# Performance work log

Hardware: AMD Instinct MI355X
Metric: run time of the kernel (lower is better)

## Reference

```python
"""One inference step of a hybrid decoder trunk with parallel head groups (Hymba-style).

Each layer: RMSNorm -> ONE combined input projection whose columns are split between
  (A) a short gated convolution group (LFM2 style): y = B * conv3(C * xt), depthwise width-3 causal conv
  (B) an mLSTM matrix-memory group (xLSTM style), exponential input gate, sigmoid forget gate,
      running-max stabiliser, chunkwise-parallel form that is exactly the per-token recurrence
-> per-group RMSNorm (per-head for mLSTM, then sigmoid output gate) -> concat -> ONE output projection
-> residual add -> RMSNorm -> SwiGLU FFN -> residual add.  Final RMSNorm after the stack.

Inputs:
  x_prompt (BATCH, SEQ, D_MODEL), x_sample (DEC_BATCH, DEC_SEQ, D_MODEL)
  state_conv    (DEPTH, DEC_BATCH, CONV_W-1, D_CONV)   last 2 conv-input rows C*xt
  state_mlstm_C (DEPTH, DEC_BATCH, ML_HEADS, ML_DK, ML_DV)  stabilised matrix memory
  state_mlstm_n (DEPTH, DEC_BATCH, ML_HEADS, ML_DK)         stabilised normaliser
  state_mlstm_m (DEPTH, DEC_BATCH, ML_HEADS)                running-max stabiliser
  followed by the weights (shared by both request groups).
Output tuple:
  (y_prompt (BATCH, SEQ, D_MODEL), y_sample (DEC_BATCH, DEC_SEQ, D_MODEL),
   p_conv (DEPTH, BATCH, CONV_W-1, D_CONV), p_C (DEPTH, BATCH, H, DK, DV),
   p_n (DEPTH, BATCH, H, DK), p_m (DEPTH, BATCH, H),
   s_conv (DEPTH, DEC_BATCH, CONV_W-1, D_CONV), s_C (DEPTH, DEC_BATCH, H, DK, DV),
   s_n (DEPTH, DEC_BATCH, H, DK), s_m (DEPTH, DEC_BATCH, H))
"""
import math
import jax, jax.numpy as jnp
from jax import lax

D_MODEL = 2048
BATCH = 4
SEQ = 2048
DEPTH = 1
DEC_BATCH = 128
DEC_SEQ = 8

D_MIX = D_MODEL
D_CONV = D_MIX // 2
CONV_W = 3
ML_HEADS = 4
ML_DV = (D_MIX // 2) // ML_HEADS
ML_DK = ML_DV // 2
ML_CHUNK = 64
D_FF = ((8 * D_MODEL + 3 * 256 - 1) // (3 * 256)) * 256
EPS = 1e-6

_SPLITS = (D_CONV, D_CONV, D_CONV,
           ML_HEADS * ML_DK, ML_HEADS * ML_DK, ML_HEADS * ML_DV, ML_HEADS * ML_DV,
           ML_HEADS, ML_HEADS)
N_IN = sum(_SPLITS)
_SPLIT_IDX = [sum(_SPLITS[: i + 1]) for i in range(len(_SPLITS) - 1)]


def _rmsnorm(x, g):
    xf = x.astype(jnp.float32)
    xf = xf * lax.rsqrt(jnp.mean(xf * xf, axis=-1, keepdims=True) + EPS)
    return xf.astype(x.dtype) * g


def _mlstm_chunked(q, k, v, li, lf, C0, n0, m0):
    """Stabilised mLSTM, chunkwise form equal to the per-token recurrence.
    q,k: (B,S,H,DK)  v: (B,S,H,DV)  li: input-gate preact (B,S,H)  lf: log forget (B,S,H)
    C0: (B,H,DK,DV)  n0: (B,H,DK)  m0: (B,H). Returns h (B,S,H,DV) and final (C,n,m)."""
    Bsz, S, H, DK = q.shape
    DV = v.shape[-1]
    L = math.gcd(S, ML_CHUNK)
    nc = S // L

    def to_chunks(a):
        a = a.reshape((Bsz, nc, L) + a.shape[2:])
        return jnp.moveaxis(a, (1, 2), (0, 3))

    causal = jnp.tril(jnp.ones((L, L), dtype=bool))

    def step(carry, inp):
        C, n, m = carry
        qc, kc, vc, lic, lfc = inp
        b = jnp.cumsum(lfc, axis=-1)
        dmat = b[..., :, None] - b[..., None, :] + lic[..., None, :]
        dmat = jnp.where(causal, dmat, -jnp.inf)
        inter = b + m[..., None]
        m_t = jnp.maximum(inter, jnp.max(dmat, axis=-1))
        w = jnp.exp(dmat - m_t[..., None])
        a_inter = jnp.exp(inter - m_t)
        s = jnp.einsum('bhtd,bhsd->bhts', qc, kc) * w
        num = a_inter[..., None] * jnp.einsum('bhtd,bhde->bhte', qc, C) + jnp.einsum('bhts,bhse->bhte', s, vc)
        den = a_inter * jnp.einsum('bhtd,bhd->bht', qc, n) + jnp.sum(s, axis=-1)
        h = num / jnp.maximum(jnp.abs(den), jnp.exp(-m_t))[..., None]
        bL = b[..., -1]
        g = bL[..., None] - b + lic
        m_new = jnp.maximum(bL + m, jnp.max(g, axis=-1))
        wk = jnp.exp(g - m_new[..., None])
        sc = jnp.exp(bL + m - m_new)
        C_new = sc[..., None, None] * C + jnp.einsum('bhsd,bhse->bhde', kc * wk[..., None], vc)
        n_new = sc[..., None] * n + jnp.einsum('bhs,bhsd->bhd', wk, kc)
        return (C_new, n_new, m_new), h

    xs = (to_chunks(q), to_chunks(k), to_chunks(v), to_chunks(li), to_chunks(lf))
    (C1, n1, m1), hs = lax.scan(step, (C0, n0, m0), xs)
    h = jnp.moveaxis(hs, (0, 3), (1, 2)).reshape(Bsz, S, H, DV)
    return h, C1, n1, m1


def _layer(x, conv_buf, C0, n0, m0, n1g, w_in, b_i, b_f, conv_w, conv_g, ml_g, w_out,
           n2g, wg, wu, wd):
    Bsz, S, _ = x.shape
    xn = _rmsnorm(x, n1g)
    z = xn @ w_in
    bg, cg, xt, q, k, v, o, ig, fg = jnp.split(z, _SPLIT_IDX, axis=-1)
    u = cg * xt
    pad = jnp.concatenate([conv_buf.astype(u.dtype), u], axis=1)
    conv = sum(pad[:, j:j + S] * conv_w[j] for j in range(CONV_W))
    new_buf = pad[:, -(CONV_W - 1):].astype(jnp.float32)
    y_conv = _rmsnorm(bg * conv, conv_g)
    f32 = jnp.float32
    qh = q.reshape(Bsz, S, ML_HEADS, ML_DK).astype(f32) * (ML_DK ** -0.5)
    kh = k.reshape(Bsz, S, ML_HEADS, ML_DK).astype(f32)
    vh = v.reshape(Bsz, S, ML_HEADS, ML_DV).astype(f32)
    li = (ig + b_i).astype(f32)
    lf = jax.nn.log_sigmoid((fg + b_f).astype(f32))
    h, C1, n1, m1 = _mlstm_chunked(qh, kh, vh, li, lf,
                                   C0.astype(f32), n0.astype(f32), m0.astype(f32))
    h = _rmsnorm(h.astype(x.dtype), ml_g.reshape(ML_HEADS, ML_DV)).reshape(Bsz, S, ML_HEADS * ML_DV)
    y_ml = jax.nn.sigmoid(o) * h
    x = x + jnp.concatenate([y_conv, y_ml], axis=-1) @ w_out
    hn = _rmsnorm(x, n2g)
    x = x + (jax.nn.silu(hn @ wg) * (hn @ wu)) @ wd
    return x, new_buf, C1, n1, m1


def setup_inputs(seed: int = 0) -> dict:
    key = jax.random.key(seed)
    ks = jax.random.split(key, 24)
    nrm = jax.random.normal
    f32 = jnp.float32
    return {
        "x_prompt": nrm(ks[0], (BATCH, SEQ, D_MODEL), f32),
        "x_sample": nrm(ks[1], (DEC_BATCH, DEC_SEQ, D_MODEL), f32),
        "state_conv": nrm(ks[2], (DEPTH, DEC_BATCH, CONV_W - 1, D_CONV), f32),
        "state_mlstm_C": 0.3 * nrm(ks[3], (DEPTH, DEC_BATCH, ML_HEADS, ML_DK, ML_DV), f32),
        "state_mlstm_n": 0.5 * nrm(ks[4], (DEPTH, DEC_BATCH, ML_HEADS, ML_DK), f32),
        "state_mlstm_m": 0.5 * nrm(ks[5], (DEPTH, DEC_BATCH, ML_HEADS), f32),
        "norm1_g": 1.0 + 0.02 * nrm(ks[6], (DEPTH, D_MODEL), f32),
        "w_in": nrm(ks[7], (DEPTH, D_MODEL, N_IN), f32) * D_MODEL ** -0.5,
        "b_igate": -2.0 + 0.1 * nrm(ks[8], (DEPTH, ML_HEADS), f32),
        "b_fgate": jnp.linspace(3.0, 6.0, ML_HEADS, dtype=f32)[None] + 0.1 * nrm(ks[9], (DEPTH, ML_HEADS), f32),
        "conv_w": nrm(ks[10], (DEPTH, CONV_W, D_CONV), f32) * CONV_W ** -0.5,
        "conv_out_g": 1.0 + 0.02 * nrm(ks[11], (DEPTH, D_CONV), f32),
        "mlstm_out_g": 1.0 + 0.02 * nrm(ks[12], (DEPTH, ML_HEADS * ML_DV), f32),
        "w_out": nrm(ks[13], (DEPTH, D_MIX, D_MODEL), f32) * D_MIX ** -0.5,
        "norm2_g": 1.0 + 0.02 * nrm(ks[14], (DEPTH, D_MODEL), f32),
        "w_ffn_gate": nrm(ks[15], (DEPTH, D_MODEL, D_FF), f32) * D_MODEL ** -0.5,
        "w_ffn_up": nrm(ks[16], (DEPTH, D_MODEL, D_FF), f32) * D_MODEL ** -0.5,
        "w_ffn_down": nrm(ks[17], (DEPTH, D_FF, D_MODEL), f32) * D_FF ** -0.5,
        "final_norm_g": 1.0 + 0.02 * nrm(ks[18], (D_MODEL,), f32),
    }


def reference(x_prompt, x_sample, state_conv, state_mlstm_C, state_mlstm_n, state_mlstm_m,
              norm1_g, w_in, b_igate, b_fgate, conv_w, conv_out_g, mlstm_out_g, w_out,
              norm2_g, w_ffn_gate, w_ffn_up, w_ffn_down, final_norm_g):
    hp, hs = x_prompt, x_sample
    bp = x_prompt.shape[0]
    p_conv, p_C, p_n, p_m = [], [], [], []
    s_conv, s_C, s_n, s_m = [], [], [], []
    for l in range(DEPTH):
        params = (norm1_g[l], w_in[l], b_igate[l], b_fgate[l], conv_w[l], conv_out_g[l],
                  mlstm_out_g[l], w_out[l], norm2_g[l], w_ffn_gate[l], w_ffn_up[l], w_ffn_down[l])
        zb = jnp.zeros((bp, CONV_W - 1, D_CONV), jnp.float32)
        zC = jnp.zeros((bp, ML_HEADS, ML_DK, ML_DV), jnp.float32)
        zn = jnp.zeros((bp, ML_HEADS, ML_DK), jnp.float32)
        zm = jnp.zeros((bp, ML_HEADS), jnp.float32)
        hp, cb, C1, n1, m1 = _layer(hp, zb, zC, zn, zm, *params)
        p_conv.append(cb); p_C.append(C1); p_n.append(n1); p_m.append(m1)
        hs, cb, C1, n1, m1 = _layer(hs, state_conv[l], state_mlstm_C[l], state_mlstm_n[l],
                                    state_mlstm_m[l], *params)
        s_conv.append(cb); s_C.append(C1); s_n.append(n1); s_m.append(m1)
    y_prompt = _rmsnorm(hp, final_norm_g)
    y_sample = _rmsnorm(hs, final_norm_g)
    return (y_prompt, y_sample,
            jnp.stack(p_conv), jnp.stack(p_C), jnp.stack(p_n), jnp.stack(p_m),
            jnp.stack(s_conv), jnp.stack(s_C), jnp.stack(s_n), jnp.stack(s_m))
```

## Files before the change

kernel.hip:

```cpp
#include <hip/hip_runtime.h>
#include <cstdio>
#include <cstdint>

constexpr int D = 2048, SEQ = 2048, NB = 4, DB = 128, DS = 8;
constexpr int MP = NB * SEQ, MS = DB * DS, M = MP + MS;
constexpr int DC = 1024, NH = 4, DK = 128, DV = 256;
constexpr int NZ = 6144, NIN = 6152, FF = 5632, N3 = 2 * FF;
constexpr float EPS = 1e-6f;
constexpr float QSCALE = 0.08838834764831845f;
constexpr int ZC_BG = 0, ZC_CG = 1024, ZC_XT = 2048, ZC_Q = 3072, ZC_K = 3584, ZC_V = 4096, ZC_O = 5120;
constexpr size_t O_Y = 0, O_PCONV = 18874368, O_PC = 18882560, O_PN = 19406848, O_PM = 19408896,
                 O_SCONV = 19408912, O_SC = 19671056, O_SN = 36448272, O_SM = 36513808, O_END = 36514320;
constexpr size_t MiB = 1u << 20;
constexpr size_t WS_CTL = 0, CTL_ZERO_BYTES = 1 * MiB;
constexpr size_t WS_W1 = 1 * MiB, WS_W2 = 25 * MiB, WS_W3 = 33 * MiB, WS_W4 = 77 * MiB;
constexpr size_t WS_A = 99 * MiB;
constexpr size_t WS_B = 135 * MiB;
constexpr size_t WS_C = 243 * MiB;
constexpr size_t WS_GATES = WS_C + 36 * MiB;
constexpr size_t WS_END = 283 * MiB;
constexpr int CW_TMO = 0, CW_CODE = 1;
constexpr int CW_BAR = 4096;
constexpr int CW_SSQ1 = 65536, CW_SSQ2 = 65536 + 16384;
constexpr int NWAVES = 8;
constexpr int RING_OFF = 0, RING_BYTES = 131072;
constexpr int LDSCTL_OFF = RING_BYTES, MISC_OFF = LDSCTL_OFF + 320;
constexpr int LDS_BYTES = 147456;

namespace pg8 {
#define PG8_LAS __attribute__((address_space(3)))
typedef unsigned short bf16_t;
typedef short bf16x8 __attribute__((ext_vector_type(8)));
typedef float f32x4 __attribute__((ext_vector_type(4)));
typedef unsigned u32x4 __attribute__((ext_vector_type(4)));
constexpr int BM = 256, BK = 64, HALF = 128, HTB = HALF * BK * 2  , STAGE_BYTES = 8 * HTB, NXCD = 8, WGM = 8;

__host__ __device__ __forceinline__ int lds_byte(int r, int c) { const int st = (r >> 4) * 2 + (c >> 5), rr = r & 15, cc = c & 31, ob = rr * 64 + cc * 2; return st * 1024 + (ob ^ (((ob >> 9) & 1) << 5)); }
__host__ __device__ __forceinline__ void stage_rc(int b, int& R, int& C) { const int st = b / 1024, sb = b % 1024, swz = sb ^ (((sb >> 9) & 1) << 5); R = (st >> 1) * 16 + swz / 64; C = (st & 1) * 32 + (swz % 64) / 2; }
__host__ __device__ __forceinline__ int perm32(int rho) { const int n = rho >> 4, i = rho & 15; return 8 * (i >> 2) + 4 * n + (i & 3); }

struct Unit { int pm, pn; };
struct Gemm { const bf16_t* A; const bf16_t* Bt; int M, N, K; };

struct StaticOrder {
    int nM, nN, nwg, G, c;
    __host__ __device__ void init(int M, int N, int G_, int c_) { nM = M / BM; nN = N / BM; nwg = nM * nN; G = G_; c = c_; }
    __host__ __device__ bool next(int i, Unit& u) const {
        const long L = (long)i * G + c; if (L >= nwg) return false;
        int wgid = (int)L; { const int q = nwg / NXCD, r = nwg % NXCD, xcd = wgid % NXCD, off = wgid / NXCD; wgid = (xcd < r ? xcd * (q + 1) : r * (q + 1) + (xcd - r) * q) + off; }
        const int nig = WGM * nN, gid = wgid / nig, fm = gid * WGM, gsz = (nM - fm) < WGM ? (nM - fm) : WGM;
        u.pm = fm + ((wgid % nig) % gsz); u.pn = (wgid % nig) / gsz; return true;
    }
    __device__ __forceinline__ void a_ready(const Unit&) const {}
    __device__ __forceinline__ void done(const Unit&) const {}
};
__device__ __forceinline__ unsigned cvt_pk_bf16(float lo, float hi) { unsigned r; asm volatile("v_cvt_pk_bf16_f32 %0, %1, %2" : "=v"(r) : "v"(lo), "v"(hi)); return r; }
typedef float f32x2 __attribute__((ext_vector_type(2)));
struct EpiZ {
    static constexpr bool PERM = true, AFTER_DRAIN = false;
    bf16_t* O; int ldc;
    __device__ __forceinline__ void operator()(const f32x4 (&acc)[2][2][4][2], const Unit& u, int wr, int wc, int fr, int fq) const {
        const int row0 = u.pm * BM + wr * 64 + fr, col0 = u.pn * BM + wc * 32 + 8 * fq;
#pragma unroll
        for (int ai = 0; ai < 2; ++ai)
#pragma unroll
            for (int m = 0; m < 4; ++m) { bf16_t* rowp = O + (size_t)(row0 + ai * HALF + m * 16) * ldc + col0;
#pragma unroll
                for (int bj = 0; bj < 2; ++bj) { const f32x4 v0 = acc[ai][bj][m][0], v1 = acc[ai][bj][m][1];
                    u32x4 w; w.x = cvt_pk_bf16(v0[0], v0[1]); w.y = cvt_pk_bf16(v0[2], v0[3]); w.z = cvt_pk_bf16(v1[0], v1[1]); w.w = cvt_pk_bf16(v1[2], v1[3]);
                    *(u32x4*)(rowp + bj * HALF) = w; } }
    }
};
struct EpiRes {
    static constexpr bool PERM = true, AFTER_DRAIN = false;
    const float* xp; const float* xs; int rows_p; float* out; bf16_t* X1b; float* ssq;
    __device__ __forceinline__ void operator()(const f32x4 (&acc)[2][2][4][2], const Unit& u, int wr, int wc, int fr, int fq) const {
        const int row0 = u.pm * BM + wr * 64 + fr, col0 = u.pn * BM + wc * 32 + 8 * fq;
#pragma unroll
        for (int ai = 0; ai < 2; ++ai)
#pragma unroll
            for (int m = 0; m < 4; ++m) {
                const int row = row0 + ai * HALF + m * 16;
                const float* xr = (row < rows_p ? xp + (size_t)row * 2048 : xs + (size_t)(row - rows_p) * 2048) + col0;
                float* orow = out + (size_t)row * 2048 + col0; float s = 0.f;
#pragma unroll
                for (int bj = 0; bj < 2; ++bj) {
                    const f32x4 v0 = acc[ai][bj][m][0] + *(const f32x4*)(xr + bj * HALF), v1 = acc[ai][bj][m][1] + *(const f32x4*)(xr + bj * HALF + 4);
                    *(f32x4*)(orow + bj * HALF) = v0; *(f32x4*)(orow + bj * HALF + 4) = v1;
                    s += (v0[0] * v0[0] + v0[1] * v0[1]) + (v0[2] * v0[2] + v0[3] * v0[3]) + (v1[0] * v1[0] + v1[1] * v1[1]) + (v1[2] * v1[2] + v1[3] * v1[3]);
                    if (X1b) { u32x4 w; w.x = cvt_pk_bf16(v0[0], v0[1]); w.y = cvt_pk_bf16(v0[2], v0[3]); w.z = cvt_pk_bf16(v1[0], v1[1]); w.w = cvt_pk_bf16(v1[2], v1[3]);
                        *(u32x4*)(X1b + (size_t)row * 2048 + col0 + bj * HALF) = w; }
                }
                s += __shfl_xor(s, 16); s += __shfl_xor(s, 32);
                if (fq == 0) atomicAdd(ssq + row, s);
                asm volatile("" ::: "memory");
            }
    }
};
struct EpiH {
    static constexpr bool PERM = true, AFTER_DRAIN = false;
    bf16_t* H; const float* ssq;
    __device__ __forceinline__ void operator()(const f32x4 (&acc)[2][2][4][2], const Unit& u, int wr, int wc, int fr, int fq) const {
        const int row0 = u.pm * BM + wr * 64 + fr, col0 = u.pn * HALF + wc * 32 + 8 * fq;
#pragma unroll
        for (int ai = 0; ai < 2; ++ai)
#pragma unroll
            for (int m = 0; m < 4; ++m) {
                const int row = row0 + ai * HALF + m * 16;
// ... 54 lines not shown
        PG8_WAIT_V(2); PG8_BAR;
        PG8_STAGE(PG8_SB(1, 0), cB + kstep, voffB); PG8_STAGE(PG8_SA(1, 0), cA + kstep, voffA); PG8_STAGE(PG8_SB(1, 1), cB + hstep + kstep, voffB);
        PG8_WAIT_V(6); PG8_BAR;
    } else {
        PG8_STAGE(PG8_SB(0, 0), cB, voffB); PG8_STAGE(PG8_SA(0, 0), cA, voffA); PG8_STAGE(PG8_SB(0, 1), cB + hstep, voffB); PG8_STAGE(PG8_SA(0, 1), cA + hstep, voffA);
        if (wr == 1) PG8_BAR;
        PG8_WAIT_V(4); PG8_BAR;
        PG8_STAGE(PG8_SB(1, 0), cB + kstep, voffB); PG8_STAGE(PG8_SA(1, 0), cA + kstep, voffA); PG8_STAGE(PG8_SB(1, 1), cB + hstep + kstep, voffB);
        PG8_WAIT_V(6); PG8_BAR;
    }
    for (;;) {
        const bool has_next = S.next(ui + 1, nxt);
        const char* nA = has_next ? (const char*)g.A + (size_t)nxt.pm * tstep : cA; const char* nB = has_next ? (const char*)g.Bt + (size_t)nxt.pn * tstep : cB;
        for (int t = 0; t < nt; t += 2) {
            const bool last = (t == nt - 2);
            const char* a1 = cA + (size_t)(t + 1) * kstep;
            const char* a2 = last ? nA : cA + (size_t)(t + 2) * kstep; const char* b2 = last ? nB : cB + (size_t)(t + 2) * kstep;
            const char* a3 = a2 + kstep; const char* b3 = b2 + kstep;
            if (last && has_next) S.a_ready(nxt);
            if constexpr (SP2) {
            PG8_LDB(B0, 0, 0); PG8_LDB(B1, 0, 1); PG8_SCHED; PG8_LDA(At, 0, 0); PG8_STAGE(PG8_SA(1, 1), a1 + hstep, voffA);
            PG8_WAIT_V(8); PG8_WAIT_L(0); PG8_BAR; PG8_MMA(0, 0, At, B0); PG8_MMA(0, 1, At, B1); PG8_BAR; PG8_SCHED;
            PG8_LDA(At, 0, 1); PG8_STAGE(PG8_SB(0, 0), b2, voffB); PG8_STAGE(PG8_SB(0, 1), b2 + hstep, voffB); PG8_STAGE(PG8_SA(0, 0), a2, voffA);
            PG8_WAIT_V(8); PG8_WAIT_L(0); PG8_BAR; PG8_MMA(1, 0, At, B0); PG8_MMA(1, 1, At, B1); PG8_BAR; PG8_SCHED;
            PG8_LDB(B0, 1, 0); PG8_LDB(B1, 1, 1); PG8_SCHED; PG8_LDA(At, 1, 0); PG8_STAGE(PG8_SA(0, 1), a2 + hstep, voffA);
            PG8_WAIT_V(8); PG8_WAIT_L(0); PG8_BAR; PG8_MMA(0, 0, At, B0); PG8_MMA(0, 1, At, B1); PG8_BAR; PG8_SCHED;
            PG8_LDA(At, 1, 1); PG8_STAGE(PG8_SB(1, 0), b3, voffB); PG8_STAGE(PG8_SB(1, 1), b3 + hstep, voffB); PG8_STAGE(PG8_SA(1, 0), a3, voffA);
            PG8_WAIT_V(8); PG8_WAIT_L(0); PG8_BAR; PG8_MMA(1, 0, At, B0); PG8_MMA(1, 1, At, B1); PG8_BAR; PG8_SCHED;
            } else {
            PG8_LDB(B0, 0, 0); PG8_SCHED; PG8_LDA(At, 0, 0); PG8_STAGE(PG8_SA(1, 1), a1 + hstep, voffA);
            PG8_WAIT_L(8); PG8_BAR; PG8_WAIT_L(0); PG8_MMA(0, 0, At, B0); PG8_BAR; PG8_SCHED;
            PG8_LDB(B1, 0, 1); PG8_STAGE(PG8_SB(0, 0), b2, voffB);
            PG8_BAR; PG8_WAIT_L(0); PG8_MMA(0, 1, At, B1); PG8_BAR;
            PG8_LDA(At, 0, 1); PG8_STAGE(PG8_SA(0, 0), a2, voffA);
            PG8_BAR; PG8_WAIT_L(0); PG8_MMA(1, 0, At, B0); PG8_BAR; PG8_SCHED;
            PG8_STAGE(PG8_SB(0, 1), b2 + hstep, voffB);
            PG8_WAIT_V(6); PG8_BAR; PG8_MMA(1, 1, At, B1); PG8_BAR;
            PG8_LDB(B0, 1, 0); PG8_SCHED; PG8_LDA(At, 1, 0); PG8_STAGE(PG8_SA(0, 1), a2 + hstep, voffA);
            PG8_WAIT_L(8); PG8_BAR; PG8_WAIT_L(0); PG8_MMA(0, 0, At, B0); PG8_BAR; PG8_SCHED;
            PG8_LDB(B1, 1, 1); PG8_STAGE(PG8_SB(1, 0), b3, voffB);
            PG8_BAR; PG8_WAIT_L(0); PG8_MMA(0, 1, At, B1); PG8_BAR;
            PG8_LDA(At, 1, 1); PG8_STAGE(PG8_SA(1, 0), a3, voffA);
            PG8_BAR; PG8_WAIT_L(0); PG8_MMA(1, 0, At, B0); PG8_BAR; PG8_SCHED;
            PG8_STAGE(PG8_SB(1, 1), b3 + hstep, voffB);
            PG8_WAIT_V(6); PG8_BAR; PG8_MMA(1, 1, At, B1); PG8_BAR;
            }
        }
        if constexpr (ALIGN_EPI) { if (wr == 0) PG8_BAR; }
        if constexpr (!Epi::AFTER_DRAIN) { E(acc, cur, wr, wc, fr, fq); S.done(cur); }
        if (!has_next) break;
#pragma unroll
        for (int a = 0; a < 2; ++a)
#pragma unroll
            for (int b = 0; b < 2; ++b)
#pragma unroll
                for (int m = 0; m < 4; ++m)
#pragma unroll
                    for (int n = 0; n < 2; ++n) acc[a][b][m][n] = (f32x4){0.f, 0.f, 0.f, 0.f};
        cur = nxt; cA = nA; cB = nB; ++ui;
        if constexpr (ALIGN_EPI) { if (wr == 1) PG8_BAR; }
    }
    PG8_WAIT_V(0);
    if constexpr (!ALIGN_EPI) { if (wr == 0) PG8_BAR; }
    PG8_BAR;
    if constexpr (Epi::AFTER_DRAIN) { E.fused(acc, cur, wr, wc, fr, fq, lds, wid, lane); S.done(cur); }
#undef PG8_SA
#undef PG8_SB
#undef PG8_STAGE
#undef PG8_LDA
#undef PG8_LDB
#undef PG8_MMA
#undef PG8_WAIT_V
#undef PG8_WAIT_L
#undef PG8_BAR
#undef PG8_SCHED
}
}
#ifndef PG8_SP2
#define PG8_SP2 true
#endif
#ifndef PG8_ALIGN
#define PG8_ALIGN true
#endif
#define GAS __attribute__((address_space(1)))
#define LAS __attribute__((address_space(3)))
typedef unsigned short bf16;
typedef unsigned v4u __attribute__((ext_vector_type(4)));
typedef float f32x4 __attribute__((ext_vector_type(4)));
typedef short bf16x8 __attribute__((ext_vector_type(8)));
typedef GAS unsigned gu32;
typedef GAS unsigned long long gu64;
#define RLX_AGENT __ATOMIC_RELAXED, __HIP_MEMORY_SCOPE_AGENT
#define LDS_WAIT() asm volatile("s_waitcnt lgkmcnt(0)" ::: "memory")
#define VM_WAIT() asm volatile("s_waitcnt vmcnt(0)" ::: "memory")
__device__ __forceinline__ unsigned f2bf(float f) { unsigned u = __builtin_bit_cast(unsigned, f); return (u + 0x7fffu + ((u >> 16) & 1u)) >> 16; }
__device__ __forceinline__ unsigned pk2(float lo, float hi) { return f2bf(lo) | (f2bf(hi) << 16); }
__device__ __forceinline__ float bf2f(unsigned b) { return __builtin_bit_cast(float, b << 16); }
__device__ __forceinline__ float wave_sum(float v) {
#pragma unroll
    for (int o = 1; o < 64; o <<= 1) v += __shfl_xor(v, o);
    return v;
}
__device__ __forceinline__ float sigmoidf_(float x) { return 1.f / (1.f + __expf(-x)); }
__device__ __forceinline__ float log_sigmoid(float x) { return fminf(x, 0.f) - log1pf(__expf(-fabsf(x))); }

#define XB_TMO      128
#define XB_XCNT(j)  (256  + 64 * (j))
#define XB_XSUB(j)  (1280 + 64 * (j))
#define XB_XGEN(j)  (2304 + 64 * (j))
#define XB_TOP      3328
#define XB_TOPGEN   3392
#define XCD_BAR_WORDS 3456
#define XB_SPIN_CAP (1u << 18)

__device__ __forceinline__ unsigned xb_ld(unsigned* p)              { return __hip_atomic_load(p, __ATOMIC_RELAXED, __HIP_MEMORY_SCOPE_AGENT); }
__device__ __forceinline__ unsigned xb_add(unsigned* p, unsigned v) { return __hip_atomic_fetch_add(p, v, __ATOMIC_RELAXED, __HIP_MEMORY_SCOPE_AGENT); }
__device__ __forceinline__ unsigned xb_xcc_id() { return (unsigned)__builtin_amdgcn_s_getreg((3 << 11) | 20) & 0xFu; }
#define XB_SPIN(cond, bar) do { unsigned _sp = 0; while (cond) { __builtin_amdgcn_s_sleep(1); \
    if ((++_sp & 255u) == 0u) { if (xb_ld(&(bar)[XB_TMO])) break; if (_sp > XB_SPIN_CAP) { atomicAdd(&(bar)[XB_TMO], 1u); break; } } } } while (0)

struct XcdBarrier {
    unsigned* bar; unsigned x;
    volatile LAS unsigned* st;
};

__device__ __forceinline__ XcdBarrier xcd_barrier_post(unsigned* bar, volatile LAS unsigned* st) {
    XcdBarrier b; b.bar = bar; b.x = xb_xcc_id(); b.st = st;
    if (threadIdx.x == 0) (void)xb_add(&bar[XB_XCNT(b.x)], 1u);
    return b;
}
__device__ __forceinline__ void xcd_barrier_complete(unsigned* bar, unsigned x, unsigned& nloc, unsigned& nx) {
    const unsigned G = gridDim.x * gridDim.y * gridDim.z;
    unsigned sum, cnt, mine, sp = 0u;
    for (;;) {
        sum = 0u; cnt = 0u; mine = 0u;
#pragma unroll
        for (unsigned j = 0; j < 16; ++j) { const unsigned c = xb_ld(&bar[XB_XCNT(j)]); sum += c; cnt += (c > 0u) ? 1u : 0u; mine = (j == x) ? c : mine; }
        if (sum == G) break;
        __builtin_amdgcn_s_sleep(1);
        if ((++sp & 255u) == 0u) { if (xb_ld(&bar[XB_TMO])) break; if (sp > XB_SPIN_CAP) { atomicAdd(&bar[XB_TMO], 1u); break; } }
    }
    nloc = mine > 0u ? mine : 1u; nx = cnt > 0u ? cnt : 1u;
}

__device__ __forceinline__ void xcd_barrier(const XcdBarrier& b) {
    asm volatile("s_waitcnt vmcnt(0)" ::: "memory");
    __syncthreads();
    if (threadIdx.x == 0) {
        unsigned* bar = b.bar;
        __builtin_amdgcn_s_waitcnt(0);
        unsigned nloc = b.st[0], nx = b.st[1];
        if (nloc == 0u) { xcd_barrier_complete(bar, b.x, nloc, nx); b.st[0] = nloc; b.st[1] = nx; }
        const unsigned old = xb_add(&bar[XB_XSUB(b.x)], 1u);
        const unsigned gen = old / nloc;
        if (old + 1u == (gen + 1u) * nloc) {
            __builtin_amdgcn_fence(__ATOMIC_RELEASE, "agent");
            asm volatile("s_waitcnt vmcnt(0)" ::: "memory");
            const unsigned og = xb_add(&bar[XB_TOP], 1u);
            const unsigned tg = og / nx;
            if (og + 1u == (tg + 1u) * nx) xb_add(&bar[XB_TOPGEN], 1u);
            else XB_SPIN(xb_ld(&bar[XB_TOPGEN]) == tg, bar);
            __builtin_amdgcn_fence(__ATOMIC_ACQUIRE, "agent");
            xb_add(&bar[XB_XGEN(b.x)], 1u);
            asm volatile("s_waitcnt vmcnt(0)" ::: "memory");
        } else {
            XB_SPIN(xb_ld(&bar[XB_XGEN(b.x)]) == gen, bar);
// ... 497 lines not shown
        if (t >= S - 2) { float* o = dout + (prompt ? O_PCONV : O_SCONV) + ((size_t)b * 2 + (t - (S - 2))) * DC + c; *o = u[2]; }
    }
    ss = wave_sum(ss); if ((tid & 63) == 0) red[tid >> 6] = ss; __syncthreads();
    const float r = rsqrtf((red[0] + red[1] + red[2] + red[3]) * (1.f / DC) + EPS);
#pragma unroll
    for (int i = 0; i < 4; ++i) { const int c = tid * 4 + i; YC[(size_t)m * D + c] = (bf16_t)f2bf(tt[i] * r * conv_g[c]); }
}

__global__ void __launch_bounds__(256) k_mlstm_naive(const bf16_t* __restrict__ Z, const float* __restrict__ gates, const float* __restrict__ C0, const float* __restrict__ n0, const float* __restrict__ m0,
                              const float* __restrict__ ml_g, bf16_t* __restrict__ YC, float* __restrict__ dout) {
    __shared__ float qs[DK], ks[DK], ns[DK], red[8];
    const int e = threadIdx.x, h = blockIdx.x & 3, sb = blockIdx.x >> 2;
    const bool prompt = sb < NB; const int b = prompt ? sb : sb - NB; const int S = prompt ? SEQ : DS; const int row0 = prompt ? b * SEQ : MP + b * DS;
    float C[DK]; float mm;
    if (prompt) {
#pragma unroll
        for (int d = 0; d < DK; ++d) C[d] = 0.f;
        if (e < DK) ns[e] = 0.f; mm = 0.f;
    } else {
        const float* c0 = C0 + ((size_t)(b * NH + h) * DK) * DV + e;
#pragma unroll
        for (int d = 0; d < DK; ++d) C[d] = c0[(size_t)d * DV];
        if (e < DK) ns[e] = n0[(size_t)(b * NH + h) * DK + e]; mm = m0[b * NH + h];
    }
    const float gml = ml_g[h * DV + e];
    __syncthreads();
    for (int t = 0; t < S; ++t) {
        const size_t row = row0 + t; const bf16_t* zr = Z + row * NZ;
        const float li = gates[row * 8 + h], lf = gates[row * 8 + 4 + h];
        const float mn = fmaxf(lf + mm, li), fp = __expf(lf + mm - mn), ip = __expf(li - mn); mm = mn;
        if (e < DK) { qs[e] = bf2f(zr[ZC_Q + h * DK + e]) * QSCALE; ks[e] = bf2f(zr[ZC_K + h * DK + e]); }
        const float ve = bf2f(zr[ZC_V + h * DV + e]);
        __syncthreads();
        float acc = 0.f;
#pragma unroll
        for (int d = 0; d < DK; ++d) { C[d] = fp * C[d] + (ip * ks[d]) * ve; acc += qs[d] * C[d]; }
        float dp = 0.f;
        if (e < DK) { const float nn = fp * ns[e] + ip * ks[e]; ns[e] = nn; dp = qs[e] * nn; }
        dp = wave_sum(dp); float hs2;
        if ((e & 63) == 0) red[e >> 6] = dp;
        __syncthreads();
        const float den = red[0] + red[1];
        const float hv = acc / fmaxf(fabsf(den), __expf(-mn));
        hs2 = wave_sum(hv * hv);
        if ((e & 63) == 0) red[4 + (e >> 6)] = hs2;
        __syncthreads();
        const float rr = rsqrtf((red[4] + red[5] + red[6] + red[7]) * (1.f / DV) + EPS);
        const float o = bf2f(zr[ZC_O + h * DV + e]);
        YC[row * D + DC + h * DV + e] = (bf16_t)f2bf(sigmoidf_(o) * hv * rr * gml);
        __syncthreads();
    }
    float* oc = dout + (prompt ? O_PC : O_SC) + ((size_t)(b * NH + h) * DK) * DV + e;
#pragma unroll
    for (int d = 0; d < DK; ++d) oc[(size_t)d * DV] = C[d];
    if (e < DK) dout[(prompt ? O_PN : O_SN) + (size_t)(b * NH + h) * DK + e] = ns[e];
    if (e == 0) dout[(prompt ? O_PM : O_SM) + b * NH + h] = mm;
}

struct Args { const float* in[19]; float* out; unsigned char* ws; int ph_lo, ph_hi, li, pad; };
__global__ void __launch_bounds__(NWAVES * 64, 2) mk_fwd(Args args) {
    extern __shared__ __attribute__((aligned(16))) unsigned char lds[];
    Frame F;
    F.lds = (LAS unsigned char*)lds;
    F.MISC = (volatile LAS unsigned*)(F.lds + MISC_OFF);
    F.tid = threadIdx.x; F.lane = F.tid & 63; F.wave = __builtin_amdgcn_readfirstlane(F.tid >> 6);
    F.G = gridDim.x; { const int bx = blockIdx.x; F.vcu = (F.G % 8 == 0) ? (bx % 8) * (F.G / 8) + bx / 8 : bx; }
    unsigned char* ws = args.ws;
    F.ctl = (gu32*)(ws + WS_CTL);
    F.x_p = args.in[0]; F.x_s = args.in[1]; F.st_conv = args.in[2]; F.st_C = args.in[3]; F.st_n = args.in[4]; F.st_m = args.in[5];
    F.g1 = args.in[6]; F.w_in = args.in[7]; F.b_i = args.in[8]; F.b_f = args.in[9]; F.conv_w = args.in[10]; F.conv_g = args.in[11]; F.ml_g = args.in[12];
    F.w_out = args.in[13]; F.g2 = args.in[14]; F.wg = args.in[15]; F.wu = args.in[16]; F.wd = args.in[17]; F.fg = args.in[18]; F.out = args.out;
    F.W1 = (bf16*)(ws + WS_W1); F.W2 = (bf16*)(ws + WS_W2); F.W3 = (bf16*)(ws + WS_W3); F.W4 = (bf16*)(ws + WS_W4);
    F.XN = (bf16*)(ws + WS_A); F.YC = (bf16*)(ws + WS_A); F.Z = (bf16*)(ws + WS_B); F.HB = (bf16*)(ws + WS_B); F.X1b = (bf16*)(ws + WS_C);
    F.gates = (float*)(ws + WS_GATES); F.ssq1 = (float*)(ws + WS_CTL) + CW_SSQ1; F.ssq2 = (float*)(ws + WS_CTL) + CW_SSQ2;
    for (int u = F.tid; u < (LDS_BYTES - LDSCTL_OFF) / 4; u += NWAVES * 64) ((LAS unsigned*)(F.lds + LDSCTL_OFF))[u] = 0u;
    __syncthreads();
    XcdBarrier bar = xcd_barrier_post((unsigned*)(F.ctl + CW_BAR) + args.li * XCD_BAR_WORDS, F.MISC + 8);
    const int lo = args.ph_lo, hi = args.ph_hi;
#define IN(k) (lo <= (k) && (k) < hi)
#define SEAM(k) do { if (IN(k) && IN((k) + 1)) xcd_barrier(bar); } while (0)

    if (IN(0)) { p0_prologue(F); } SEAM(0);
    if (IN(1)) {
        pg8::Gemm g{F.XN, F.W1, M, NZ, D}; pg8::StaticOrder S; S.init(M, NZ, F.G, (int)blockIdx.x);
        pg8::EpiZ E{F.Z, NZ};
        pg8::gemm_phase<pg8::EpiZ, pg8::StaticOrder, PG8_ALIGN, PG8_SP2>(F.lds + RING_OFF, g, S, E);
    } SEAM(1);
    if (IN(2)) { p2_phase(F, ws); } SEAM(2);
    if (IN(3)) { p3_phase(F, ws); } SEAM(3);
    if (IN(4)) {
        pg8::Gemm g{F.YC, F.W2, M, D, D}; pg8::StaticOrder S; S.init(M, D, F.G, (int)blockIdx.x);
        pg8::EpiRes E{F.x_p, F.x_s, MP, F.out, F.X1b, F.ssq1};
        pg8::gemm_phase<pg8::EpiRes, pg8::StaticOrder, PG8_ALIGN, PG8_SP2>(F.lds + RING_OFF, g, S, E);
    } SEAM(4);
    if (IN(5)) {
        pg8::Gemm g{F.X1b, F.W3, M, N3, D}; pg8::StaticOrder S; S.init(M, N3, F.G, (int)blockIdx.x);
        pg8::EpiH E{F.HB, F.ssq1};
        pg8::gemm_phase<pg8::EpiH, pg8::StaticOrder, PG8_ALIGN, PG8_SP2>(F.lds + RING_OFF, g, S, E);
    } SEAM(5);
    if (IN(6)) {
        pg8::Gemm g{F.HB, F.W4, M, D, FF}; pg8::StaticOrder S; S.init(M, D, F.G, (int)blockIdx.x);
        pg8::EpiRes E{F.out, F.out, M, F.out, nullptr, F.ssq2};
        pg8::gemm_phase<pg8::EpiRes, pg8::StaticOrder, PG8_ALIGN, PG8_SP2>(F.lds + RING_OFF, g, S, E);
    } SEAM(6);
    if (IN(7)) { final_norm_phase(F); }
#undef IN
#undef SEAM
}

extern "C" void kernel_launch(void* const* d_in, const int* in_sizes, int n_in, void* d_out, int out_size, void* d_ws, size_t ws_size, hipStream_t stream) {
    static int grid = 0;
    if (grid == 0) {
        if (n_in != 19 || (size_t)out_size != O_END || ws_size < WS_END) { fprintf(stderr, "kernel_launch: unexpected shapes: n_in %d out %d ws %zu; nothing launched\n", n_in, out_size, ws_size); grid = -1; return; }
        int dev = 0, cus = 0;
        if (hipGetDevice(&dev) != hipSuccess || hipDeviceGetAttribute(&cus, hipDeviceAttributeMultiprocessorCount, dev) != hipSuccess) { grid = -1; return; }
        if (hipFuncSetAttribute((const void*)mk_fwd, hipFuncAttributeMaxDynamicSharedMemorySize, LDS_BYTES) != hipSuccess) { fprintf(stderr, "kernel_launch: hipFuncSetAttribute failed\n"); grid = -1; return; }
        grid = cus;
    }
    if (grid < 0) return;
    unsigned char* ws = (unsigned char*)d_ws; float* out = (float*)d_out;
    (void)hipMemsetAsync(ws + WS_CTL, 0, CTL_ZERO_BYTES, stream);
    Args a{};
    for (int i = 0; i < 19; ++i) a.in[i] = (const float*)d_in[i];
    a.out = out; a.ws = ws;
    a.ph_lo = 0; a.ph_hi = 8; a.li = 0;
    hipLaunchKernelGGL(mk_fwd, dim3(grid), dim3(NWAVES * 64), LDS_BYTES, stream, a);
}
```

Baseline: 1.340 ms.

## Replace 256-row GEMM tiles with 288-row tiles and a new pipelined mainloop

Adds a new GEMM engine that uses 288x256 output tiles, built from three 96-row A sub-tiles, and a restaged double-buffered pipeline. It also enlarges the LDS ring to hold the larger stages, and moves all four projection GEMMs onto it. M = 9216 divides evenly by 288, so the tile count changes and the work should map more evenly onto the CU count. The risks are higher register pressure from the larger accumulator, a reshaped wait/barrier schedule, and uneven load staging across waves.

```diff
diff --git a/kernel.hip b/kernel.hip
--- a/kernel.hip
+++ b/kernel.hip
@@ -23,7 +23,7 @@
 constexpr int CW_BAR = 4096;
 constexpr int CW_SSQ1 = 65536, CW_SSQ2 = 65536 + 16384;
 constexpr int NWAVES = 8;
-constexpr int RING_OFF = 0, RING_BYTES = 131072;
+constexpr int RING_OFF = 0, RING_BYTES = 139264;
 constexpr int LDSCTL_OFF = RING_BYTES, MISC_OFF = LDSCTL_OFF + 320;
 constexpr int LDS_BYTES = 147456;
 
@@ -244,6 +244,166 @@
 #ifndef PG8_ALIGN
 #define PG8_ALIGN true
 #endif
+namespace pg9 {
+using pg8::lds_byte; using pg8::stage_rc; using pg8::perm32; using pg8::cvt_pk_bf16; using pg8::bf16_t; using pg8::bf16x8; using pg8::f32x4; using pg8::u32x4; using pg8::Gemm;
+constexpr int BMR = 288, BN = 256, BK = 64, HALF = 128, TH = 96, ATB = TH * BK * 2  , HTB = HALF * BK * 2  , STAGE_BYTES = 6 * ATB + 4 * HTB  , NXCD = 8, WGM = 8;
+struct Unit { int pm, pn; };
+struct StaticOrder {
+    int nM, nN, nwg, G, c;
+    __host__ __device__ void init(int M, int N, int G_, int c_) { nM = M / BMR; nN = N / BN; nwg = nM * nN; G = G_; c = c_; }
+    __host__ __device__ bool next(int i, Unit& u) const {
+        const long L = (long)i * G + c; if (L >= nwg) return false;
+        int wgid = (int)L; { const int q = nwg / NXCD, r = nwg % NXCD, xcd = wgid % NXCD, off = wgid / NXCD; wgid = (xcd < r ? xcd * (q + 1) : r * (q + 1) + (xcd - r) * q) + off; }
+        const int nig = WGM * nN, gid = wgid / nig, fm = gid * WGM, gsz = (nM - fm) < WGM ? (nM - fm) : WGM;
+        u.pm = fm + ((wgid % nig) % gsz); u.pn = (wgid % nig) / gsz; return true;
+    }
+};
+typedef f32x4 Acc[3][2][3][2];
+
+struct EpiZ {
+    bf16_t* O; int ldc;
+    __device__ __forceinline__ void operator()(const Acc& acc, const Unit& u, int wr, int wc, int fr, int fq) const {
+        const int row0 = u.pm * BMR + wr * 144 + fr, col0 = u.pn * BN + wc * 32 + 8 * fq;
+#pragma unroll
+        for (int ai = 0; ai < 3; ++ai)
+#pragma unroll
+            for (int m = 0; m < 3; ++m) { bf16_t* rowp = O + (size_t)(row0 + ai * 48 + m * 16) * ldc + col0;
+#pragma unroll
+                for (int bj = 0; bj < 2; ++bj) { const f32x4 v0 = acc[ai][bj][m][0], v1 = acc[ai][bj][m][1];
+                    u32x4 w; w.x = cvt_pk_bf16(v0[0], v0[1]); w.y = cvt_pk_bf16(v0[2], v0[3]); w.z = cvt_pk_bf16(v1[0], v1[1]); w.w = cvt_pk_bf16(v1[2], v1[3]);
+                    *(u32x4*)(rowp + bj * HALF) = w; } }
+    }
+};
+struct EpiRes {
+    const float* xp; const float* xs; int rows_p; float* out; bf16_t* X1b; float* ssq;
+    __device__ __forceinline__ void operator()(const Acc& acc, const Unit& u, int wr, int wc, int fr, int fq) const {
+        const int row0 = u.pm * BMR + wr * 144 + fr, col0 = u.pn * BN + wc * 32 + 8 * fq;
+#pragma unroll
+        for (int ai = 0; ai < 3; ++ai)
+#pragma unroll
+            for (int m = 0; m < 3; ++m) {
+                const int row = row0 + ai * 48 + m * 16;
+                const float* xr = (row < rows_p ? xp + (size_t)row * 2048 : xs + (size_t)(row - rows_p) * 2048) + col0;
+                float* orow = out + (size_t)row * 2048 + col0; float s = 0.f;
+#pragma unroll
+                for (int bj = 0; bj < 2; ++bj) {
+                    const f32x4 v0 = acc[ai][bj][m][0] + *(const f32x4*)(xr + bj * HALF), v1 = acc[ai][bj][m][1] + *(const f32x4*)(xr + bj * HALF + 4);
+                    *(f32x4*)(orow + bj * HALF) = v0; *(f32x4*)(orow + bj * HALF + 4) = v1;
+                    s += (v0[0] * v0[0] + v0[1] * v0[1]) + (v0[2] * v0[2] + v0[3] * v0[3]) + (v1[0] * v1[0] + v1[1] * v1[1]) + (v1[2] * v1[2] + v1[3] * v1[3]);
+                    if (X1b) { u32x4 w; w.x = cvt_pk_bf16(v0[0], v0[1]); w.y = cvt_pk_bf16(v0[2], v0[3]); w.z = cvt_pk_bf16(v1[0], v1[1]); w.w = cvt_pk_bf16(v1[2], v1[3]);
+                        *(u32x4*)(X1b + (size_t)row * 2048 + col0 + bj * HALF) = w; }
+                }
+                s += __shfl_xor(s, 16); s += __shfl_xor(s, 32);
+                if (fq == 0) atomicAdd(ssq + row, s);
+                asm volatile("" ::: "memory");
+            }
+    }
+};
+struct EpiH {
+    bf16_t* H; const float* ssq;
+    __device__ __forceinline__ void operator()(const Acc& acc, const Unit& u, int wr, int wc, int fr, int fq) const {
+        const int row0 = u.pm * BMR + wr * 144 + fr, col0 = u.pn * HALF + wc * 32 + 8 * fq;
+#pragma unroll
+        for (int ai = 0; ai < 3; ++ai)
+#pragma unroll
+            for (int m = 0; m < 3; ++m) {
+                const int row = row0 + ai * 48 + m * 16;
+                const float r = rsqrtf(ssq[row] * (1.0f / 2048.0f) + 1e-6f);
+                float h[8];
+#pragma unroll
+                for (int n = 0; n < 2; ++n)
+#pragma unroll
+                    for (int j = 0; j < 4; ++j) { const float g = acc[ai][0][m][n][j] * r, up = acc[ai][1][m][n][j] * r;
+                        h[4 * n + j] = g * __builtin_amdgcn_rcpf(1.0f + __expf(-g)) * up; }
+                u32x4 w; w.x = cvt_pk_bf16(h[0], h[1]); w.y = cvt_pk_bf16(h[2], h[3]); w.z = cvt_pk_bf16(h[4], h[5]); w.w = cvt_pk_bf16(h[6], h[7]);
+                *(u32x4*)(H + (size_t)row * 5632 + col0) = w;
+            }
+    }
+};
+
+template <class Epi, bool ALIGN_EPI = true>
+__device__ __forceinline__ void gemm_phase(PG8_LAS unsigned char* lds, const Gemm g, const StaticOrder& S, const Epi& E) {
+    const int tid = threadIdx.x, wid = __builtin_amdgcn_readfirstlane(tid >> 6), lane = tid & 63, wr = wid >> 2, wc = wid & 3, fr = lane & 15, fq = lane >> 4;
+    const int K = g.K, nt = K / BK;
+    unsigned voffA[2], voffB[2];
+#pragma unroll
+    for (int i = 0; i < 2; ++i) { int R, C; stage_rc(tid * 16 + i * 8192, R, C); const int Rb = (R & ~31) + perm32(R & 31); const int Ra = 144 * (R / 48) + (R % 48);
+        voffA[i] = (unsigned)(Ra * K + C) * 2u; voffB[i] = (unsigned)(Rb * K + C) * 2u; }
+    const size_t kstep = (size_t)(BK * 2);
+    const size_t hstep = (size_t)HALF * K * 2;
+    const size_t thA = (size_t)48 * K * 2;
+    const size_t tstepA = (size_t)BMR * K * 2, tstepB = (size_t)BN * K * 2;
+    const unsigned ldsw = (unsigned)wid * 1024u;
+    const int aoff = lds_byte(wr * 48 + fr, fq * 8), boff = lds_byte(wc * 32 + fr, fq * 8);
+#define PG9_SA(b, a) (((b) * 3 + (a)) * ATB)
+#define PG9_SB(b, h) (6 * ATB + ((b) * 2 + (h)) * HTB)
+#define PG9_STAGE_B(bufoff, gbase) do { _Pragma("unroll") for (int _i = 0; _i < 2; ++_i) \
+        __builtin_amdgcn_global_load_lds((const unsigned*)((const char*)(gbase) + voffB[_i]), (PG8_LAS unsigned*)(lds + (bufoff) + ldsw + _i * 8192), 16, 0, 0); } while (0)
+#define PG9_STAGE_A(bufoff, gbase) do { __builtin_amdgcn_global_load_lds((const unsigned*)((const char*)(gbase) + voffA[0]), (PG8_LAS unsigned*)(lds + (bufoff) + ldsw), 16, 0, 0); \
+        if (wr == 0) __builtin_amdgcn_global_load_lds((const unsigned*)((const char*)(gbase) + voffA[1]), (PG8_LAS unsigned*)(lds + (bufoff) + ldsw + 8192), 16, 0, 0); } while (0)
+#define PG9_LDA(dst, b, a) do { _Pragma("unroll") for (int m = 0; m < 3; ++m) _Pragma("unroll") for (int k = 0; k < 2; ++k) dst[m][k] = *(const PG8_LAS bf16x8*)(lds + PG9_SA(b, a) + aoff + m * 2048 + k * 1024); } while (0)
+#define PG9_LDB(dst, b, h) do { _Pragma("unroll") for (int n = 0; n < 2; ++n) _Pragma("unroll") for (int k = 0; k < 2; ++k) dst[n][k] = *(const PG8_LAS bf16x8*)(lds + PG9_SB(b, h) + boff + n * 2048 + k * 1024); } while (0)
+#define PG9_MMA(ai, bj, At, Bt) do { __builtin_amdgcn_s_setprio(1); _Pragma("unroll") for (int m = 0; m < 3; ++m) _Pragma("unroll") for (int n = 0; n < 2; ++n) _Pragma("unroll") for (int k = 0; k < 2; ++k) \
+        acc[ai][bj][m][n] = __builtin_amdgcn_mfma_f32_16x16x32_bf16(Bt[n][k], At[m][k], acc[ai][bj][m][n], 0, 0, 0); __builtin_amdgcn_s_setprio(0); } while (0)
+#define PG9_WAIT_V(n0, n1) do { if (wr == 0) asm volatile("s_waitcnt vmcnt(" #n0 ")" ::: "memory"); else asm volatile("s_waitcnt vmcnt(" #n1 ")" ::: "memory"); } while (0)
+#define PG9_WAIT_L0 asm volatile("s_waitcnt lgkmcnt(0)" ::: "memory")
+#define PG9_BAR __builtin_amdgcn_s_barrier()
+#define PG9_SCHED __builtin_amdgcn_sched_barrier(0)
+#define PG9_ZERO() do { _Pragma("unroll") for (int a = 0; a < 3; ++a) _Pragma("unroll") for (int b = 0; b < 2; ++b) _Pragma("unroll") for (int m = 0; m < 3; ++m) _Pragma("unroll") for (int n = 0; n < 2; ++n) acc[a][b][m][n] = (f32x4){0.f, 0.f, 0.f, 0.f}; } while (0)
+    Unit cur, nxt; int ui = 0;
+    if (!S.next(0, cur)) return;
+    Acc acc; PG9_ZERO();
+    bf16x8 At[3][2], B0[2][2], B1[2][2];
+    const char* cA = (const char*)g.A + (size_t)cur.pm * tstepA; const char* cB = (const char*)g.Bt + (size_t)cur.pn * tstepB;
+    PG9_STAGE_B(PG9_SB(0, 0), cB); PG9_STAGE_B(PG9_SB(0, 1), cB + hstep); PG9_STAGE_A(PG9_SA(0, 0), cA); PG9_STAGE_A(PG9_SA(0, 1), cA + thA); PG9_STAGE_A(PG9_SA(0, 2), cA + 2 * thA);
+    PG9_STAGE_B(PG9_SB(1, 0), cB + kstep); PG9_STAGE_B(PG9_SB(1, 1), cB + hstep + kstep); PG9_STAGE_A(PG9_SA(1, 0), cA + kstep); PG9_STAGE_A(PG9_SA(1, 1), cA + thA + kstep);
+    if (wr == 1) PG9_BAR;
+    PG9_WAIT_V(12, 8); PG9_BAR; PG9_BAR;
+    for (;;) {
+        const bool has_next = S.next(ui + 1, nxt);
+        const char* nA = has_next ? (const char*)g.A + (size_t)nxt.pm * tstepA : cA; const char* nB = has_next ? (const char*)g.Bt + (size_t)nxt.pn * tstepB : cB;
+        for (int t = 0; t < nt; t += 2) {
+            const bool last = (t == nt - 2);
+            const char* a1 = cA + (size_t)(t + 1) * kstep;
+            const char* a2 = last ? nA : cA + (size_t)(t + 2) * kstep; const char* b2 = last ? nB : cB + (size_t)(t + 2) * kstep;
+            const char* a3 = a2 + kstep; const char* b3 = b2 + kstep;
+            PG9_LDB(B0, 0, 0); PG9_LDB(B1, 0, 1); PG9_SCHED; PG9_LDA(At, 0, 0); PG9_STAGE_A(PG9_SA(1, 2), a1 + 2 * thA);
+            PG9_WAIT_V(12, 8); PG9_WAIT_L0; PG9_BAR; PG9_MMA(0, 0, At, B0); PG9_MMA(0, 1, At, B1); PG9_BAR; PG9_SCHED;
+            PG9_LDA(At, 0, 1); PG9_STAGE_B(PG9_SB(0, 0), b2); PG9_STAGE_B(PG9_SB(0, 1), b2 + hstep); PG9_STAGE_A(PG9_SA(0, 0), a2);
+            PG9_WAIT_V(16, 12); PG9_WAIT_L0; PG9_BAR; PG9_MMA(1, 0, At, B0); PG9_MMA(1, 1, At, B1); PG9_BAR; PG9_SCHED;
+            PG9_LDA(At, 0, 2); PG9_STAGE_A(PG9_SA(0, 1), a2 + thA);
+            PG9_WAIT_V(12, 8); PG9_WAIT_L0; PG9_BAR; PG9_MMA(2, 0, At, B0); PG9_MMA(2, 1, At, B1); PG9_BAR; PG9_SCHED;
+            PG9_LDB(B0, 1, 0); PG9_LDB(B1, 1, 1); PG9_SCHED; PG9_LDA(At, 1, 0); PG9_STAGE_A(PG9_SA(0, 2), a2 + 2 * thA);
+            PG9_WAIT_V(12, 8); PG9_WAIT_L0; PG9_BAR; PG9_MMA(0, 0, At, B0); PG9_MMA(0, 1, At, B1); PG9_BAR; PG9_SCHED;
+            PG9_LDA(At, 1, 1); PG9_STAGE_B(PG9_SB(1, 0), b3); PG9_STAGE_B(PG9_SB(1, 1), b3 + hstep); PG9_STAGE_A(PG9_SA(1, 0), a3);
+            PG9_WAIT_V(16, 12); PG9_WAIT_L0; PG9_BAR; PG9_MMA(1, 0, At, B0); PG9_MMA(1, 1, At, B1); PG9_BAR; PG9_SCHED;
+            PG9_LDA(At, 1, 2); PG9_STAGE_A(PG9_SA(1, 1), a3 + thA);
+            PG9_WAIT_V(12, 8); PG9_WAIT_L0; PG9_BAR; PG9_MMA(2, 0, At, B0); PG9_MMA(2, 1, At, B1); PG9_BAR; PG9_SCHED;
+        }
+        if constexpr (ALIGN_EPI) { if (wr == 0) PG9_BAR; }
+        E(acc, cur, wr, wc, fr, fq);
+        if (!has_next) break;
+        PG9_ZERO();
+        cur = nxt; cA = nA; cB = nB; ++ui;
+        if constexpr (ALIGN_EPI) { if (wr == 1) PG9_BAR; }
+    }
+    asm volatile("s_waitcnt vmcnt(0)" ::: "memory");
+    if constexpr (!ALIGN_EPI) { if (wr == 0) PG9_BAR; }
+    PG9_BAR;
+#undef PG9_SA
+#undef PG9_SB
+#undef PG9_STAGE_A
+#undef PG9_STAGE_B
+#undef PG9_LDA
+#undef PG9_LDB
+#undef PG9_MMA
+#undef PG9_WAIT_V
+#undef PG9_WAIT_L0
+#undef PG9_BAR
+#undef PG9_SCHED
+#undef PG9_ZERO
+}
+}
 #define GAS __attribute__((address_space(1)))
 #define LAS __attribute__((address_space(3)))
 typedef unsigned short bf16;
@@ -907,26 +1067,26 @@
 
     if (IN(0)) { p0_prologue(F); } SEAM(0);
     if (IN(1)) {
-        pg8::Gemm g{F.XN, F.W1, M, NZ, D}; pg8::StaticOrder S; S.init(M, NZ, F.G, (int)blockIdx.x);
-        pg8::EpiZ E{F.Z, NZ};
-        pg8::gemm_phase<pg8::EpiZ, pg8::StaticOrder, PG8_ALIGN, PG8_SP2>(F.lds + RING_OFF, g, S, E);
+        pg8::Gemm g{F.XN, F.W1, M, NZ, D}; pg9::StaticOrder S; S.init(M, NZ, F.G, (int)blockIdx.x);
+        pg9::EpiZ E{F.Z, NZ};
+        pg9::gemm_phase<pg9::EpiZ>(F.lds + RING_OFF, g, S, E);
     } SEAM(1);
     if (IN(2)) { p2_phase(F, ws); } SEAM(2);
     if (IN(3)) { p3_phase(F, ws); } SEAM(3);
     if (IN(4)) {
-        pg8::Gemm g{F.YC, F.W2, M, D, D}; pg8::StaticOrder S; S.init(M, D, F.G, (int)blockIdx.x);
-        pg8::EpiRes E{F.x_p, F.x_s, MP, F.out, F.X1b, F.ssq1};
-        pg8::gemm_phase<pg8::EpiRes, pg8::StaticOrder, PG8_ALIGN, PG8_SP2>(F.lds + RING_OFF, g, S, E);
+        pg8::Gemm g{F.YC, F.W2, M, D, D}; pg9::StaticOrder S; S.init(M, D, F.G, (int)blockIdx.x);
+        pg9::EpiRes E{F.x_p, F.x_s, MP, F.out, F.X1b, F.ssq1};
+        pg9::gemm_phase<pg9::EpiRes>(F.lds + RING_OFF, g, S, E);
     } SEAM(4);
     if (IN(5)) {
-        pg8::Gemm g{F.X1b, F.W3, M, N3, D}; pg8::StaticOrder S; S.init(M, N3, F.G, (int)blockIdx.x);
-        pg8::EpiH E{F.HB, F.ssq1};
-        pg8::gemm_phase<pg8::EpiH, pg8::StaticOrder, PG8_ALIGN, PG8_SP2>(F.lds + RING_OFF, g, S, E);
+        pg8::Gemm g{F.X1b, F.W3, M, N3, D}; pg9::StaticOrder S; S.init(M, N3, F.G, (int)blockIdx.x);
+        pg9::EpiH E{F.HB, F.ssq1};
+        pg9::gemm_phase<pg9::EpiH>(F.lds + RING_OFF, g, S, E);
     } SEAM(5);
     if (IN(6)) {
-        pg8::Gemm g{F.HB, F.W4, M, D, FF}; pg8::StaticOrder S; S.init(M, D, F.G, (int)blockIdx.x);
-        pg8::EpiRes E{F.out, F.out, M, F.out, nullptr, F.ssq2};
-        pg8::gemm_phase<pg8::EpiRes, pg8::StaticOrder, PG8_ALIGN, PG8_SP2>(F.lds + RING_OFF, g, S, E);
+        pg8::Gemm g{F.HB, F.W4, M, D, FF}; pg9::StaticOrder S; S.init(M, D, F.G, (int)blockIdx.x);
+        pg9::EpiRes E{F.out, F.out, M, F.out, nullptr, F.ssq2};
+        pg9::gemm_phase<pg9::EpiRes>(F.lds + RING_OFF, g, S, E);
     } SEAM(6);
     if (IN(7)) { final_norm_phase(F); }
 #undef IN
```

After: 1.194 ms. 1.12x faster.
